# Performance work log

Hardware: AMD Instinct MI355X
Metric: run time of the kernel (lower is better)

Reference implementation:

```python
"""One layer of a hybrid bidirectional encoder trunk applied to two request batches
with the same parameter arrays.

Layer (pre-norm, plain residuals):
  xn = RMSNorm(x)
  [q|k|v|u|Bg|Cg|gate_logits] = xn @ w_in                (one combined projection)
  a  = 2-D neighbourhood attention(q, k, v) over the token grid (8 heads x 64)
  c  = Bg * conv3_depthwise(Cg * u)                        (short gated conv, 512 ch)
  g_a, g_c = sigmoid(gate_logits + b_gate)                 (per-channel, D_MODEL wide)
  x  = x + (g_a * (a @ w_attn_branch) + g_c * (c @ w_conv_branch)) @ w_out
  x  = x + SwiGLU(RMSNorm(x))
y = RMSNorm_final(x)

Inputs : x_prompt (BATCH, SEQ, D_MODEL), x_sample (DEC_BATCH, DEC_SEQ, D_MODEL), weights.
Outputs: (y_prompt (BATCH, SEQ, D_MODEL), y_sample (DEC_BATCH, DEC_SEQ, D_MODEL)).
"""
import jax, jax.numpy as jnp
from jax import lax
import numpy as np

D_MODEL = 1024
BATCH = 8
SEQ = 8192
DEPTH = 1
DEC_BATCH = 2
DEC_SEQ = 8192

GRID_W = 64
N_HEADS = 8
HEAD_DIM = 64
D_ATTN = N_HEADS * HEAD_DIM
D_CONV = 512
CONV_W = 3
WIN_ROWS_MAX = 8
WIN_COLS = 16
COL_BLOCK = 16
KEY_COL_BLOCK = COL_BLOCK + WIN_COLS
N_COL_BLOCKS = GRID_W // COL_BLOCK
N_BRANCHES = 2
D_IN_PROJ = 3 * D_ATTN + 3 * D_CONV + N_BRANCHES * D_MODEL
D_FF = ((8 * D_MODEL + 3 * 256 - 1) // (3 * 256)) * 256
RMS_EPS = 1e-6
NEG_INF = -1e30


def rms_norm(x, g):
    xf = x.astype(jnp.float32)
    y = xf * lax.rsqrt(jnp.mean(xf * xf, axis=-1, keepdims=True) + RMS_EPS)
    return (y * g.astype(jnp.float32)).astype(x.dtype)


def neighbourhood_attention(q, k, v, rpb):
    """q, k, v: (B, L, D_ATTN); rpb: (N_HEADS, 2*WIN_ROWS_MAX-1, 2*WIN_COLS-1).
    Each query attends to the clamped min(8, ROWS) x 16 window of grid neighbours.
    Keys/values are gathered per query grid row: the row band via dynamic_slice,
    then a 32-column key block per 16-column query block, masked to the exact window."""
    bsz, seq_len, _ = q.shape
    rows = seq_len // GRID_W
    wr = min(WIN_ROWS_MAX, rows)
    qg = q.reshape(bsz, rows, N_COL_BLOCKS, COL_BLOCK, N_HEADS, HEAD_DIM)
    kg = k.reshape(bsz, rows, GRID_W, N_HEADS, HEAD_DIM)
    vg = v.reshape(bsz, rows, GRID_W, N_HEADS, HEAD_DIM)

    j = np.arange(N_COL_BLOCKS)
    kcol = np.clip(j * COL_BLOCK - WIN_COLS // 2, 0, GRID_W - KEY_COL_BLOCK)[:, None] + np.arange(KEY_COL_BLOCK)[None, :]
    qcol = j[:, None] * COL_BLOCK + np.arange(COL_BLOCK)[None, :]
    cstart = np.clip(qcol - WIN_COLS // 2, 0, GRID_W - WIN_COLS)
    valid = (kcol[:, None, :] >= cstart[:, :, None]) & (kcol[:, None, :] < cstart[:, :, None] + WIN_COLS)
    col_idx = np.clip(kcol[:, None, :] - qcol[:, :, None] + WIN_COLS - 1, 0, 2 * WIN_COLS - 2)
    valid = jnp.asarray(valid)
    rpb_cols = rpb[:, :, col_idx]
    scale = HEAD_DIM ** -0.5

    def row_step(r):
        rs = jnp.clip(r - wr // 2, 0, rows - wr)
        qb = lax.dynamic_index_in_dim(qg, r, axis=1, keepdims=False)
        kr = lax.dynamic_slice_in_dim(kg, rs, wr, axis=1)
        vr = lax.dynamic_slice_in_dim(vg, rs, wr, axis=1)
        kb = kr[:, :, kcol]
        vb = vr[:, :, kcol]
        s = jnp.einsum('bjqhd,bwjkhd->bhjqwk', qb, kb).astype(jnp.float32) * scale
        ri = rs + jnp.arange(wr) - r + (WIN_ROWS_MAX - 1)
        bias = jnp.take(rpb_cols, ri, axis=1).transpose(0, 2, 3, 1, 4)
        s = s + bias[None].astype(jnp.float32)
        s = jnp.where(valid[None, None, :, :, None, :], s, NEG_INF)
        sh = s.shape
        p = jax.nn.softmax(s.reshape(sh[:4] + (wr * KEY_COL_BLOCK,)), axis=-1).reshape(sh)
        return jnp.einsum('bhjqwk,bwjkhd->bjqhd', p.astype(v.dtype), vb)

    out = lax.map(row_step, jnp.arange(rows))
    return out.transpose(1, 0, 2, 3, 4, 5).reshape(bsz, seq_len, D_ATTN)


def short_conv(z, w):
    """Centred depthwise width-3 convolution over positions. z: (B, L, C), w: (3, C)."""
    zp = jnp.pad(z, ((0, 0), (1, 1), (0, 0)))
    return zp[:, :-2] * w[0] + zp[:, 1:-1] * w[1] + zp[:, 2:] * w[2]


def mixer(xn, w_in, b_gate, rpb, conv_w, w_attn_branch, w_conv_branch, w_out):
    proj = jnp.einsum('bld,de->ble', xn, w_in)
    splits = np.cumsum([D_ATTN, D_ATTN, D_ATTN, D_CONV, D_CONV, D_CONV])
    q, k, v, u, bg, cg, gl = jnp.split(proj, splits, axis=-1)
    a = neighbourhood_attention(q, k, v, rpb)
    c = bg * short_conv(cg * u, conv_w)
    gates = jax.nn.sigmoid(gl + b_gate)
    g_a, g_c = jnp.split(gates, 2, axis=-1)
    merged = g_a * jnp.einsum('ble,ed->bld', a, w_attn_branch) + g_c * jnp.einsum('ble,ed->bld', c, w_conv_branch)
    return jnp.einsum('bld,de->ble', merged, w_out)


def swiglu(xn, w_ffn_in, w_ffn_down):
    h = jnp.einsum('bld,df->blf', xn, w_ffn_in)
    gate, up = jnp.split(h, 2, axis=-1)
    return jnp.einsum('blf,fd->bld', jax.nn.silu(gate) * up, w_ffn_down)


def trunk(x, norm_mix_g, w_in, b_gate, rpb, conv_w, w_attn_branch, w_conv_branch, w_out,
          norm_ffn_g, w_ffn_in, w_ffn_down, norm_final_g):
    for i in range(DEPTH):
        x = x + mixer(rms_norm(x, norm_mix_g[i]), w_in[i], b_gate[i], rpb[i], conv_w[i],
                      w_attn_branch[i], w_conv_branch[i], w_out[i])
        x = x + swiglu(rms_norm(x, norm_ffn_g[i]), w_ffn_in[i], w_ffn_down[i])
    return rms_norm(x, norm_final_g)


def setup_inputs(seed: int = 0) -> dict:
    key = jax.random.key(seed)
    ks = jax.random.split(key, 16)
    f32 = jnp.float32
    n = lambda k, shape, s: jax.random.normal(k, shape, f32) * s
    return {
        "x_prompt": n(ks[0], (BATCH, SEQ, D_MODEL), 1.0),
        "x_sample": n(ks[1], (DEC_BATCH, DEC_SEQ, D_MODEL), 1.0),
        "norm_mix_g": 1.0 + n(ks[2], (DEPTH, D_MODEL), 0.02),
        "w_in": n(ks[3], (DEPTH, D_MODEL, D_IN_PROJ), D_MODEL ** -0.5),
        "b_gate": n(ks[4], (DEPTH, N_BRANCHES * D_MODEL), 0.02),
        "rpb": n(ks[5], (DEPTH, N_HEADS, 2 * WIN_ROWS_MAX - 1, 2 * WIN_COLS - 1), 0.5),
        "conv_w": n(ks[6], (DEPTH, CONV_W, D_CONV), CONV_W ** -0.5),
        "w_attn_branch": n(ks[7], (DEPTH, D_ATTN, D_MODEL), D_ATTN ** -0.5),
        "w_conv_branch": n(ks[8], (DEPTH, D_CONV, D_MODEL), D_CONV ** -0.5),
        "w_out": n(ks[9], (DEPTH, D_MODEL, D_MODEL), D_MODEL ** -0.5),
        "norm_ffn_g": 1.0 + n(ks[10], (DEPTH, D_MODEL), 0.02),
        "w_ffn_in": n(ks[11], (DEPTH, D_MODEL, 2 * D_FF), D_MODEL ** -0.5),
        "w_ffn_down": n(ks[12], (DEPTH, D_FF, D_MODEL), D_FF ** -0.5),
        "norm_final_g": 1.0 + n(ks[13], (D_MODEL,), 0.02),
    }


def reference(x_prompt, x_sample, norm_mix_g, w_in, b_gate, rpb, conv_w, w_attn_branch,
              w_conv_branch, w_out, norm_ffn_g, w_ffn_in, w_ffn_down, norm_final_g):
    y_prompt = trunk(x_prompt, norm_mix_g, w_in, b_gate, rpb, conv_w, w_attn_branch, w_conv_branch,
                     w_out, norm_ffn_g, w_ffn_in, w_ffn_down, norm_final_g)
    y_sample = trunk(x_sample, norm_mix_g, w_in, b_gate, rpb, conv_w, w_attn_branch, w_conv_branch,
                     w_out, norm_ffn_g, w_ffn_in, w_ffn_down, norm_final_g)
    return (y_prompt, y_sample)
```

## Files before the change

### kernel.hip

```cpp
#include <hip/hip_runtime.h>
#include <hip/hip_cooperative_groups.h>
#include <cstdio>
#include <cstdint>
namespace cg = cooperative_groups;

#define DI __device__ __forceinline__
#define LAS __attribute__((address_space(3)))
typedef unsigned short bf16_t;
typedef short bf16x8 __attribute__((ext_vector_type(8)));
typedef short s16x4 __attribute__((ext_vector_type(4)));
typedef float f32x4 __attribute__((ext_vector_type(4)));
typedef float f32x2 __attribute__((ext_vector_type(2)));
typedef unsigned u32x4 __attribute__((ext_vector_type(4)));
typedef unsigned u32x2 __attribute__((ext_vector_type(2)));
typedef __bf16 bf16x2n __attribute__((ext_vector_type(2)));

constexpr int M = 81920, MP = 65536, D = 1024, DA = 512, DFF = 2816, SEQ = 8192;
constexpr int NIN = 5120, NMAIN = 4608;
constexpr float RMS_EPS = 1e-6f, LOG2E = 1.4426950408889634f;
constexpr float QSCALE = 0.125f * LOG2E;
constexpr size_t MiB = 1u << 20;
constexpr size_t WS_WIN = 1 * MiB, WS_WA = 11 * MiB, WS_WC = 12 * MiB, WS_WOUT = 13 * MiB, WS_WFI = 15 * MiB, WS_WFD = 26 * MiB;
constexpr size_t WS_RSQ1 = 32 * MiB, WS_RSQ2 = 38 * MiB;
constexpr size_t WS_G = 44 * MiB, WS_Q = 364 * MiB, WS_K = 444 * MiB, WS_VT = 524 * MiB, WS_UBC = 604 * MiB, WS_XN = 844 * MiB;
constexpr size_t WS_AC = WS_XN, WS_MG = WS_Q, WS_X1B = WS_VT, WS_ACT = WS_G, WS_END = 1004 * MiB;
constexpr int LDS_BYTES = 147456, MISC_OFF = 143360;

DI unsigned pk2(float lo, float hi) { f32x2 v = {lo, hi}; return __builtin_bit_cast(unsigned, __builtin_convertvector(v, bf16x2n)); }
DI float bf_lo(unsigned w) { return __uint_as_float(w << 16); }
DI float bf_hi(unsigned w) { return __uint_as_float(w & 0xffff0000u); }
DI float fast_sigmoid(float v) { return __builtin_amdgcn_rcpf(1.0f + __builtin_amdgcn_exp2f(-v * LOG2E)); }

namespace pg8 {
constexpr int BM = 256, BK = 64, HALF = 128, HTB = HALF * BK * 2, STAGE_BYTES = 8 * HTB, NXCD = 8, WGM = 8;
DI int lds_byte(int r, int c) { const int st = (r >> 4) * 2 + (c >> 5), rr = r & 15, cc = c & 31, ob = rr * 64 + cc * 2; return st * 1024 + (ob ^ (((ob >> 9) & 1) << 5)); }
DI void stage_rc(int b, int& R, int& C) { const int st = b / 1024, sb = b % 1024, swz = sb ^ (((sb >> 9) & 1) << 5); R = (st >> 1) * 16 + swz / 64; C = (st & 1) * 32 + (swz % 64) / 2; }
DI int perm32(int rho) { const int n = rho >> 4, i = rho & 15; return 8 * (i >> 2) + 4 * n + (i & 3); }

struct Unit { int pm, pn; };
struct Gemm { const bf16_t* A; const bf16_t* Bt; int M, N, K, lda; };

struct StaticOrder {
    int nM, nN, nwg, G, c;
    DI void init(int M_, int N_, int G_, int c_) { nM = M_ / BM; nN = N_ / BM; nwg = nM * nN; G = G_; c = c_; }
    DI bool next(int i, Unit& u) const {
        const long L = (long)i * G + c; if (L >= nwg) return false;
        int wgid = (int)L; { const int q = nwg / NXCD, r = nwg % NXCD, xcd = wgid % NXCD, off = wgid / NXCD; wgid = (xcd < r ? xcd * (q + 1) : r * (q + 1) + (xcd - r) * q) + off; }
        const int nig = WGM * nN, gid = wgid / nig, fm = gid * WGM, gsz = (nM - fm) < WGM ? (nM - fm) : WGM;
        u.pm = fm + ((wgid % nig) % gsz); u.pn = (wgid % nig) / gsz; return true;
    }
};

template <class Epi, class Sched, bool ALIGN_EPI>
DI void gemm_phase(LAS unsigned char* lds, const Gemm g, const Sched& S, const Epi& E) {
    const int tid = threadIdx.x, wid = __builtin_amdgcn_readfirstlane(tid >> 6), lane = tid & 63, wr = wid >> 2, wc = wid & 3, fr = lane & 15, fq = lane >> 4;
    const int K = g.K, nt = K / BK, lda = g.lda;
    unsigned voffA[2], voffB[2];
#pragma unroll
    for (int i = 0; i < 2; ++i) { int R, C; stage_rc(tid * 16 + i * 8192, R, C); const int Rb = Epi::PERM ? ((R & ~31) + perm32(R & 31)) : R;
        voffA[i] = (unsigned)(R * lda + C) * 2u; voffB[i] = (unsigned)(Rb * K + C) * 2u; }
    const size_t kstep = (size_t)(BK * 2);
    const size_t hstepA = (size_t)HALF * lda * 2, hstepB = (size_t)HALF * K * 2;
    const size_t tstepA = 2 * hstepA, tstepB = 2 * hstepB;
    const unsigned ldsw = (unsigned)wid * 1024u;
    const int aoff = lds_byte(wr * 64 + fr, fq * 8), boff = lds_byte(wc * 32 + fr, fq * 8);
// ... 9 lines not shown
#define PG8_WAIT_L(n) asm volatile("s_waitcnt lgkmcnt(" #n ")" ::: "memory")
#define PG8_BAR __builtin_amdgcn_s_barrier()
#define PG8_SCHED __builtin_amdgcn_sched_barrier(0)
    Unit cur, nxt; int ui = 0;
    if (!S.next(0, cur)) return;
    f32x4 acc[2][2][4][2];
#pragma unroll
    for (int a = 0; a < 2; ++a)
#pragma unroll
        for (int b = 0; b < 2; ++b)
#pragma unroll
            for (int m = 0; m < 4; ++m)
#pragma unroll
                for (int n = 0; n < 2; ++n) acc[a][b][m][n] = (f32x4){0.f, 0.f, 0.f, 0.f};
    bf16x8 At[4][2], B0[2][2], B1[2][2];
    const char* cA = (const char*)g.A + (size_t)cur.pm * tstepA; const char* cB = (const char*)g.Bt + (size_t)cur.pn * tstepB;
    PG8_STAGE(PG8_SB(0, 0), cB, voffB); PG8_STAGE(PG8_SB(0, 1), cB + hstepB, voffB); PG8_STAGE(PG8_SA(0, 0), cA, voffA); PG8_STAGE(PG8_SA(0, 1), cA + hstepA, voffA);
    if (wr == 1) PG8_BAR;
    PG8_WAIT_V(2); PG8_BAR;
    PG8_STAGE(PG8_SB(1, 0), cB + kstep, voffB); PG8_STAGE(PG8_SA(1, 0), cA + kstep, voffA); PG8_STAGE(PG8_SB(1, 1), cB + hstepB + kstep, voffB);
    PG8_WAIT_V(6); PG8_BAR;
    for (;;) {
        const bool has_next = S.next(ui + 1, nxt);
        const char* nA = has_next ? (const char*)g.A + (size_t)nxt.pm * tstepA : cA; const char* nB = has_next ? (const char*)g.Bt + (size_t)nxt.pn * tstepB : cB;
        for (int t = 0; t < nt; t += 2) {
            const bool last = (t == nt - 2);
            const char* a1 = cA + (size_t)(t + 1) * kstep;
            const char* a2 = last ? nA : cA + (size_t)(t + 2) * kstep; const char* b2 = last ? nB : cB + (size_t)(t + 2) * kstep;
            const char* a3 = a2 + kstep; const char* b3 = b2 + kstep;
            PG8_LDB(B0, 0, 0); PG8_LDB(B1, 0, 1); PG8_SCHED; PG8_LDA(At, 0, 0); PG8_STAGE(PG8_SA(1, 1), a1 + hstepA, voffA);
            PG8_WAIT_V(8); PG8_WAIT_L(0); PG8_BAR; PG8_MMA(0, 0, At, B0); PG8_MMA(0, 1, At, B1); PG8_BAR; PG8_SCHED;
            PG8_LDA(At, 0, 1); PG8_STAGE(PG8_SB(0, 0), b2, voffB); PG8_STAGE(PG8_SB(0, 1), b2 + hstepB, voffB); PG8_STAGE(PG8_SA(0, 0), a2, voffA);
            PG8_WAIT_V(8); PG8_WAIT_L(0); PG8_BAR; PG8_MMA(1, 0, At, B0); PG8_MMA(1, 1, At, B1); PG8_BAR; PG8_SCHED;
            PG8_LDB(B0, 1, 0); PG8_LDB(B1, 1, 1); PG8_SCHED; PG8_LDA(At, 1, 0); PG8_STAGE(PG8_SA(0, 1), a2 + hstepA, voffA);
            PG8_WAIT_V(8); PG8_WAIT_L(0); PG8_BAR; PG8_MMA(0, 0, At, B0); PG8_MMA(0, 1, At, B1); PG8_BAR; PG8_SCHED;
            PG8_LDA(At, 1, 1); PG8_STAGE(PG8_SB(1, 0), b3, voffB); PG8_STAGE(PG8_SB(1, 1), b3 + hstepB, voffB); PG8_STAGE(PG8_SA(1, 0), a3, voffA);
            PG8_WAIT_V(8); PG8_WAIT_L(0); PG8_BAR; PG8_MMA(1, 0, At, B0); PG8_MMA(1, 1, At, B1); PG8_BAR; PG8_SCHED;
        }
        if constexpr (ALIGN_EPI) { if (wr == 0) PG8_BAR; }
        E(acc, cur, wr, wc, fr, fq);
        if (!has_next) break;
#pragma unroll
        for (int a = 0; a < 2; ++a)
#pragma unroll
// ... 11 lines not shown
#undef PG8_SA
#undef PG8_SB
#undef PG8_STAGE
#undef PG8_LDA
#undef PG8_LDB
#undef PG8_MMA
#undef PG8_WAIT_V
#undef PG8_WAIT_L
#undef PG8_BAR
#undef PG8_SCHED
}
}
using pg8::Unit;

struct EpiProj {
    static constexpr bool PERM = true;
    bf16_t *Q, *K, *UBC, *G; const float* bgate;
    DI void operator()(const f32x4 (&acc)[2][2][4][2], const Unit& u, int wr, int wc, int fr, int fq) const {
        const int row0 = u.pm * 256 + wr * 64 + fr, cl = wc * 32 + 8 * fq, pn = u.pn;
        bf16_t* base; int ld; float sc = 1.f; bool gate = false; int gcol = 0;
        if (pn < 2) { base = Q + pn * 256; ld = 512; sc = QSCALE; }
        else if (pn < 4) { base = K + (pn - 2) * 256; ld = 512; }
        else if (pn < 10) { base = UBC + (pn - 4) * 256; ld = 1536; }
        else { base = G + (pn - 10) * 256; ld = 2048; gate = true; gcol = (pn - 10) * 256; }
        f32x4 bv[2][2];
#pragma unroll
        for (int bj = 0; bj < 2; ++bj)
#pragma unroll
            for (int n = 0; n < 2; ++n) bv[bj][n] = gate ? *(const f32x4*)(bgate + gcol + cl + bj * 128 + 4 * n) : (f32x4){0.f, 0.f, 0.f, 0.f};
#pragma unroll
        for (int ai = 0; ai < 2; ++ai)
#pragma unroll
            for (int m = 0; m < 4; ++m) { bf16_t* rowp = base + (size_t)(row0 + ai * 128 + m * 16) * ld + cl;
#pragma unroll
                for (int bj = 0; bj < 2; ++bj) { f32x4 v0 = acc[ai][bj][m][0] + bv[bj][0], v1 = acc[ai][bj][m][1] + bv[bj][1];
                    if (gate) {
#pragma unroll
                        for (int e = 0; e < 4; ++e) { v0[e] = fast_sigmoid(v0[e]); v1[e] = fast_sigmoid(v1[e]); }
                    } else { v0 = v0 * sc; v1 = v1 * sc; }
                    u32x4 w; w.x = pk2(v0[0], v0[1]); w.y = pk2(v0[2], v0[3]); w.z = pk2(v1[0], v1[1]); w.w = pk2(v1[2], v1[3]);
                    *(u32x4*)(rowp + bj * 128) = w; } }
    }
};
struct EpiVT {
    static constexpr bool PERM = true;
    bf16_t* VT;
    DI void operator()(const f32x4 (&acc)[2][2][4][2], const Unit& u, int wr, int wc, int fr, int fq) const {
        const int ch0 = u.pm * 256 + wr * 64 + fr, tokl = u.pn * 256 + wc * 32 + 8 * fq;
#pragma unroll
        for (int ai = 0; ai < 2; ++ai)
#pragma unroll
            for (int m = 0; m < 4; ++m) { const int ch = ch0 + ai * 128 + m * 16, h = ch >> 6, d = ch & 63;
#pragma unroll
                for (int bj = 0; bj < 2; ++bj) { const int tok = tokl + bj * 128, b = tok >> 13, t = tok & 8191, row = t >> 6, col = t & 63;
                    const f32x4 v0 = acc[ai][bj][m][0], v1 = acc[ai][bj][m][1];
                    u32x4 w; w.x = pk2(v0[0], v0[1]); w.y = pk2(v0[2], v0[3]); w.z = pk2(v1[0], v1[1]); w.w = pk2(v1[2], v1[3]);
                    *(u32x4*)(VT + ((((size_t)(b * 8 + h) * 128 + row) * 64 + d) * 64 + col)) = w; } }
    }
};
struct EpiBranch {
    static constexpr bool PERM = true;
    bf16_t* MG; const bf16_t* G; int second;
    DI void operator()(const f32x4 (&acc)[2][2][4][2], const Unit& u, int wr, int wc, int fr, int fq) const {
        const int row0 = u.pm * 256 + wr * 64 + fr, c0 = u.pn * 256 + wc * 32 + 8 * fq;
#pragma unroll
        for (int ai = 0; ai < 2; ++ai) {
            u32x4 gw[4][2], ow[4][2];
#pragma unroll
            for (int m = 0; m < 4; ++m)
#pragma unroll
                for (int bj = 0; bj < 2; ++bj) { const size_t row = (size_t)(row0 + ai * 128 + m * 16); const int c = c0 + bj * 128;
                    gw[m][bj] = *(const u32x4*)(G + row * 2048 + second * 1024 + c);
                    ow[m][bj] = second ? *(const u32x4*)(MG + row * 1024 + c) : (u32x4){0u, 0u, 0u, 0u}; }
#pragma unroll
            for (int m = 0; m < 4; ++m)
#pragma unroll
                for (int bj = 0; bj < 2; ++bj) { const size_t row = (size_t)(row0 + ai * 128 + m * 16); const int c = c0 + bj * 128;
                    const u32x4 g = gw[m][bj], o = ow[m][bj];
                    f32x4 v0 = acc[ai][bj][m][0], v1 = acc[ai][bj][m][1];
                    v0[0] = v0[0] * bf_lo(g.x) + bf_lo(o.x); v0[1] = v0[1] * bf_hi(g.x) + bf_hi(o.x); v0[2] = v0[2] * bf_lo(g.y) + bf_lo(o.y); v0[3] = v0[3] * bf_hi(g.y) + bf_hi(o.y);
                    v1[0] = v1[0] * bf_lo(g.z) + bf_lo(o.z); v1[1] = v1[1] * bf_hi(g.z) + bf_hi(o.z); v1[2] = v1[2] * bf_lo(g.w) + bf_lo(o.w); v1[3] = v1[3] * bf_hi(g.w) + bf_hi(o.w);
                    u32x4 w; w.x = pk2(v0[0], v0[1]); w.y = pk2(v0[2], v0[3]); w.z = pk2(v1[0], v1[1]); w.w = pk2(v1[2], v1[3]);
                    *(u32x4*)(MG + row * 1024 + c) = w; }
        }
    }
};
struct EpiResid {
    static constexpr bool PERM = false;
    const float* xp; const float* xs; float* out; bf16_t* XB; float* RSQ; int inplace;
    DI void operator()(const f32x4 (&acc)[2][2][4][2], const Unit& u, int wr, int wc, int fr, int fq) const {
        const int row0 = u.pm * 256 + wr * 64 + fr, c0 = u.pn * 256 + wc * 32 + 4 * fq;
#pragma unroll
        for (int ai = 0; ai < 2; ++ai) {
            f32x4 xv[4][2][2];
#pragma unroll
            for (int m = 0; m < 4; ++m) { const int row = row0 + ai * 128 + m * 16;
                const float* bp = inplace ? out + (size_t)row * 1024 : (row < MP ? xp + (size_t)row * 1024 : xs + (size_t)(row - MP) * 1024);
#pragma unroll
                for (int bj = 0; bj < 2; ++bj)
#pragma unroll
                    for (int n = 0; n < 2; ++n) xv[m][bj][n] = *(const f32x4*)(bp + c0 + bj * 128 + n * 16); }
#pragma unroll
            for (int m = 0; m < 4; ++m) { const int row = row0 + ai * 128 + m * 16;
                float ss = 0.f;
#pragma unroll
                for (int bj = 0; bj < 2; ++bj)
#pragma unroll
                    for (int n = 0; n < 2; ++n) { const int c = c0 + bj * 128 + n * 16;
                        const f32x4 o = xv[m][bj][n] + acc[ai][bj][m][n];
                        *(f32x4*)(out + (size_t)row * 1024 + c) = o;
                        if (XB) { u32x2 w; w.x = pk2(o[0], o[1]); w.y = pk2(o[2], o[3]); *(u32x2*)(XB + (size_t)row * 1024 + c) = w; }
                        ss += (o[0] * o[0] + o[1] * o[1]) + (o[2] * o[2] + o[3] * o[3]); }
                ss += __shfl_xor(ss, 16); ss += __shfl_xor(ss, 32);
                if (fq == 0) RSQ[(size_t)row * 16 + u.pn * 4 + wc] = ss; }
        }
    }
};
struct EpiFfnIn {
    static constexpr bool PERM = true;
    bf16_t* ACT; const float* RSQ;
    DI void operator()(const f32x4 (&acc)[2][2][4][2], const Unit& u, int wr, int wc, int fr, int fq) const {
        const int row0 = u.pm * 256 + wr * 64 + fr, c0 = u.pn * 128 + wc * 32 + 8 * fq;
        f32x4 pr[2][4];
#pragma unroll
        for (int ai = 0; ai < 2; ++ai)
#pragma unroll
            for (int m = 0; m < 4; ++m) pr[ai][m] = *(const f32x4*)(RSQ + (size_t)(row0 + ai * 128 + m * 16) * 16 + 4 * fq);
#pragma unroll
        for (int ai = 0; ai < 2; ++ai)
#pragma unroll
            for (int m = 0; m < 4; ++m) { const size_t row = (size_t)(row0 + ai * 128 + m * 16);
                const f32x4 q = pr[ai][m];
                float s = (q[0] + q[1]) + (q[2] + q[3]); s += __shfl_xor(s, 16); s += __shfl_xor(s, 32);
// ... 1 lines not shown
                float o[8];
#pragma unroll
                for (int n = 0; n < 2; ++n)
#pragma unroll
                    for (int e = 0; e < 4; ++e) { const float gt = acc[ai][0][m][n][e] * rs, up = acc[ai][1][m][n][e] * rs; o[4 * n + e] = gt * fast_sigmoid(gt) * up; }
                u32x4 w; w.x = pk2(o[0], o[1]); w.y = pk2(o[2], o[3]); w.z = pk2(o[4], o[5]); w.w = pk2(o[6], o[7]);
                *(u32x4*)(ACT + row * DFF + c0) = w; }
    }
};

DI float wave_sum(float v) {
#pragma unroll
    for (int o = 1; o < 64; o <<= 1) v += __shfl_xor(v, o);
    return v;
}
DI void transpose_item(const float* W, int K, int N, int srccol0, const float* ks, bf16_t* WT, int dstrow0, int kb, LAS float* scr, int lane) {
    const int k0 = 64 * kb;
#pragma unroll 8
    for (int i = 0; i < 32; ++i) { const int kk = 2 * i + (lane >> 5); float v = W[(size_t)(k0 + kk) * N + srccol0 + (lane & 31)]; if (ks) v *= ks[k0 + kk]; scr[kk * 33 + (lane & 31)] = v; }
    asm volatile("s_waitcnt lgkmcnt(0)" ::: "memory");
    const int c = lane & 7;
#pragma unroll
    for (int j = 0; j < 4; ++j) { const int n = (lane >> 3) + 8 * j; const LAS float* s = scr + (8 * c) * 33 + n;
        u32x4 o; o.x = pk2(s[0 * 33], s[1 * 33]); o.y = pk2(s[2 * 33], s[3 * 33]); o.z = pk2(s[4 * 33], s[5 * 33]); o.w = pk2(s[6 * 33], s[7 * 33]);
        *(u32x4*)(WT + (size_t)(dstrow0 + n) * K + k0 + 8 * c) = o; }
    asm volatile("s_waitcnt lgkmcnt(0)" ::: "memory");
}

struct Params { const float* in[14]; float* out; unsigned char* ws; int ph_lo, ph_hi; };

DI void p0_prologue(const Params& p, LAS unsigned char* lds, int gw, int NGW, int wave, int lane) {
    unsigned char* ws = p.ws;
    LAS float* scr = (LAS float*)(lds + wave * 16384);
    const float *w_in = p.in[3], *wa = p.in[7], *wc = p.in[8], *wout = p.in[9], *gffn = p.in[10], *wfi = p.in[11], *wfd = p.in[12];
    constexpr int I_IN = 16 * (NIN / 32), I_A = 8 * 32, I_C = 8 * 32, I_O = 16 * 32, I_FI = 16 * (2 * DFF / 32), I_FD = (DFF / 64) * 32;
    constexpr int NITEMS = I_IN + I_A + I_C + I_O + I_FI + I_FD;
    for (int it = gw; it < NITEMS; it += NGW) {
        int r = it;
        if (r < I_IN) { const int nblk = NIN / 32, kb = r / nblk, n0 = 32 * (r % nblk);
            const int src = n0 < 1024 ? n0 : (n0 < NMAIN ? n0 + 512 : n0 - NMAIN + 1024);
            transpose_item(w_in, D, NIN, src, nullptr, (bf16_t*)(ws + WS_WIN), n0, kb, scr, lane); continue; } r -= I_IN;
        if (r < I_A) { transpose_item(wa, DA, D, 32 * (r % 32), nullptr, (bf16_t*)(ws + WS_WA), 32 * (r % 32), r / 32, scr, lane); continue; } r -= I_A;
        if (r < I_C) { transpose_item(wc, DA, D, 32 * (r % 32), nullptr, (bf16_t*)(ws + WS_WC), 32 * (r % 32), r / 32, scr, lane); continue; } r -= I_C;
        if (r < I_O) { transpose_item(wout, D, D, 32 * (r % 32), nullptr, (bf16_t*)(ws + WS_WOUT), 32 * (r % 32), r / 32, scr, lane); continue; } r -= I_O;
        if (r < I_FI) { const int nblk = 2 * DFF / 32, kb = r / nblk, n0 = 32 * (r % nblk);
            const int pn = n0 >> 8, within = n0 & 255, src = (within >> 7) * DFF + 128 * pn + (within & 127);
            transpose_item(wfi, D, 2 * DFF, src, gffn, (bf16_t*)(ws + WS_WFI), n0, kb, scr, lane); continue; } r -= I_FI;
        transpose_item(wfd, DFF, D, 32 * (r % 32), nullptr, (bf16_t*)(ws + WS_WFD), 32 * (r % 32), r / 32, scr, lane);
    }
    const float* gm = p.in[2];
    bf16_t* XN = (bf16_t*)(ws + WS_XN);
    f32x4 gv[4];
#pragma unroll
    for (int j = 0; j < 4; ++j) gv[j] = *((const f32x4*)gm + lane + 64 * j);
    for (int row = 2 * gw; row < M; row += 2 * NGW) {
        const float* xrow = row < MP ? p.in[0] + (size_t)row * D : p.in[1] + (size_t)(row - MP) * D;
        const f32x4* xr = (const f32x4*)xrow + lane;
        f32x4 v[2][4]; float s0 = 0.f, s1 = 0.f;
// ... 158 lines not shown
        for (int i = 0; i < 6; ++i)
#pragma unroll
            for (int e = 0; e < 4; ++e) { z[i][2 * e] = bf_lo(uu[i][e]) * bf_lo(gg[i][e]); z[i][2 * e + 1] = bf_hi(uu[i][e]) * bf_hi(gg[i][e]); }
#pragma unroll
        for (int i = 0; i < 4; ++i) { float o[8];
#pragma unroll
            for (int e = 0; e < 4; ++e) {
                o[2 * e]     = bf_lo(bg[i][e]) * (wt[0][2 * e] * z[i][2 * e] + wt[1][2 * e] * z[i + 1][2 * e] + wt[2][2 * e] * z[i + 2][2 * e]);
                o[2 * e + 1] = bf_hi(bg[i][e]) * (wt[0][2 * e + 1] * z[i][2 * e + 1] + wt[1][2 * e + 1] * z[i + 1][2 * e + 1] + wt[2][2 * e + 1] * z[i + 2][2 * e + 1]); }
            u32x4 w; w.x = pk2(o[0], o[1]); w.y = pk2(o[2], o[3]); w.z = pk2(o[4], o[5]); w.w = pk2(o[6], o[7]);
            *(u32x4*)(AC + (size_t)(tok0 + i) * 1024 + 512 + c8) = w; }
    }
}

DI void p7_final(const Params& p, int gw, int NGW, int lane) {
    const float* RSQ = (const float*)(p.ws + WS_RSQ2); const float* gf = p.in[13];
    f32x4 gv[4];
#pragma unroll
    for (int j = 0; j < 4; ++j) gv[j] = *((const f32x4*)gf + lane + 64 * j);
    for (int row = 2 * gw; row < M; row += 2 * NGW) {
        float s = lane < 32 ? RSQ[(size_t)row * 16 + lane] : 0.f;
#pragma unroll
        for (int o = 1; o < 16; o <<= 1) s += __shfl_xor(s, o);
        const float sa = __shfl(s, 0), sb = __shfl(s, 16);
        const float rs0 = 1.0f / sqrtf(sa * (1.0f / D) + RMS_EPS), rs1 = 1.0f / sqrtf(sb * (1.0f / D) + RMS_EPS);
        f32x4* xr = (f32x4*)(p.out + (size_t)row * D) + lane;
        f32x4 v[2][4];
#pragma unroll
        for (int j = 0; j < 4; ++j) { v[0][j] = xr[64 * j]; v[1][j] = xr[256 + 64 * j]; }
#pragma unroll
        for (int j = 0; j < 4; ++j) { xr[64 * j] = v[0][j] * rs0 * gv[j]; xr[256 + 64 * j] = v[1][j] * rs1 * gv[j]; }
    }
}


#define XB_TMO      128
#define XB_XCNT(j)  (256  + 64 * (j))
#define XB_XSUB(j)  (1280 + 64 * (j))
#define XB_XGEN(j)  (2304 + 64 * (j))
#define XB_TOP      3328
#define XB_TOPGEN   3392
#define XCD_BAR_WORDS 3456
#define XB_SPIN_CAP (1u << 18)
DI unsigned xb_ld(unsigned* p)              { return __hip_atomic_load(p, __ATOMIC_RELAXED, __HIP_MEMORY_SCOPE_AGENT); }
DI unsigned xb_add(unsigned* p, unsigned v) { return __hip_atomic_fetch_add(p, v, __ATOMIC_RELAXED, __HIP_MEMORY_SCOPE_AGENT); }
DI unsigned xb_xcc_id() { return (unsigned)__builtin_amdgcn_s_getreg((3 << 11) | 20) & 0xFu; }
#define XB_SPIN(cond, bar) do { unsigned _sp = 0; while (cond) { __builtin_amdgcn_s_sleep(1); \
    if ((++_sp & 255u) == 0u) { if (xb_ld(&(bar)[XB_TMO])) break; if (_sp > XB_SPIN_CAP) { atomicAdd(&(bar)[XB_TMO], 1u); break; } } } } while (0)
struct XcdBarrier { unsigned* bar; unsigned x; volatile LAS unsigned* st; };
// ... 42 lines not shown
        }
    }
    __syncthreads();
}

__global__ void __launch_bounds__(512, 2) fwd_megakernel(Params p) {
    extern __shared__ __attribute__((aligned(16))) unsigned char lds_raw[];
    LAS unsigned char* lds = (LAS unsigned char*)lds_raw;
    cg::grid_group grid = cg::this_grid();
    const int tid = threadIdx.x, lane = tid & 63, wave = __builtin_amdgcn_readfirstlane(tid >> 6);
    const int G = gridDim.x, bx = blockIdx.x;
    const int gw = bx * 8 + wave, NGW = G * 8;
    unsigned char* ws = p.ws;
    const int lo = p.ph_lo, hi = p.ph_hi;
#define IN(k) (lo <= (k) && (k) < hi)
#define SEAM(k) do { if (IN(k) && IN((k) + 1)) { if ((k) == 0) grid.sync(); else xcd_barrier(xbar); } } while (0)
    volatile LAS unsigned* misc = (volatile LAS unsigned*)(lds + MISC_OFF);
    if (tid < 16) misc[tid] = 0u;
    __syncthreads();
    const XcdBarrier xbar = xcd_barrier_post((unsigned*)ws, misc + 8);
    bf16_t* XN = (bf16_t*)(ws + WS_XN); bf16_t* Wt_in = (bf16_t*)(ws + WS_WIN);

    if (IN(0)) { p0_prologue(p, lds, gw, NGW, wave, lane); }
    SEAM(0);
    if (IN(1)) {
        { pg8::Gemm g{XN, Wt_in, M, NMAIN, D, D}; pg8::StaticOrder S; S.init(M, NMAIN, G, bx);
          EpiProj E{(bf16_t*)(ws + WS_Q), (bf16_t*)(ws + WS_K), (bf16_t*)(ws + WS_UBC), (bf16_t*)(ws + WS_G), p.in[4]};
          pg8::gemm_phase<EpiProj, pg8::StaticOrder, true>(lds, g, S, E); }
        { pg8::Gemm g{Wt_in + (size_t)NMAIN * D, XN, DA, M, D, D}; pg8::StaticOrder S; S.init(DA, M, G, bx);
          EpiVT E{(bf16_t*)(ws + WS_VT)};
          pg8::gemm_phase<EpiVT, pg8::StaticOrder, true>(lds, g, S, E); }
    }
    SEAM(1);
    if (IN(2)) { p2_conv(p, bx * 512 + tid, G * 512); p2_attention(p, lds, tid, wave, lane, G, bx); __syncthreads(); }
    SEAM(2);
    if (IN(3)) {
        { pg8::Gemm g{(bf16_t*)(ws + WS_AC), (bf16_t*)(ws + WS_WA), M, D, DA, D}; pg8::StaticOrder S; S.init(M, D, G, bx);
          EpiBranch E{(bf16_t*)(ws + WS_MG), (const bf16_t*)(ws + WS_G), 0};
          pg8::gemm_phase<EpiBranch, pg8::StaticOrder, true>(lds, g, S, E); }
        { pg8::Gemm g{(bf16_t*)(ws + WS_AC) + DA, (bf16_t*)(ws + WS_WC), M, D, DA, D}; pg8::StaticOrder S; S.init(M, D, G, bx);
          EpiBranch E{(bf16_t*)(ws + WS_MG), (const bf16_t*)(ws + WS_G), 1};
          pg8::gemm_phase<EpiBranch, pg8::StaticOrder, true>(lds, g, S, E); }
    }
    SEAM(3);
    if (IN(4)) {
        pg8::Gemm g{(bf16_t*)(ws + WS_MG), (bf16_t*)(ws + WS_WOUT), M, D, D, D}; pg8::StaticOrder S; S.init(M, D, G, bx);
        EpiResid E{p.in[0], p.in[1], p.out, (bf16_t*)(ws + WS_X1B), (float*)(ws + WS_RSQ1), 0};
        pg8::gemm_phase<EpiResid, pg8::StaticOrder, true>(lds, g, S, E);
    }
    SEAM(4);
    if (IN(5)) {
        pg8::Gemm g{(bf16_t*)(ws + WS_X1B), (bf16_t*)(ws + WS_WFI), M, 2 * DFF, D, D}; pg8::StaticOrder S; S.init(M, 2 * DFF, G, bx);
        EpiFfnIn E{(bf16_t*)(ws + WS_ACT), (const float*)(ws + WS_RSQ1)};
        pg8::gemm_phase<EpiFfnIn, pg8::StaticOrder, true>(lds, g, S, E);
    }
    SEAM(5);
    if (IN(6)) {
        pg8::Gemm g{(bf16_t*)(ws + WS_ACT), (bf16_t*)(ws + WS_WFD), M, D, DFF, DFF}; pg8::StaticOrder S; S.init(M, D, G, bx);
        EpiResid E{nullptr, nullptr, p.out, nullptr, (float*)(ws + WS_RSQ2), 1};
        pg8::gemm_phase<EpiResid, pg8::StaticOrder, true>(lds, g, S, E);
    }
    SEAM(6);
    if (IN(7)) { p7_final(p, gw, NGW, lane); }
#undef IN
#undef SEAM
}

extern "C" void kernel_launch(void* const* d_in, const int* in_sizes, int n_in, void* d_out, int out_size, void* d_ws, size_t ws_size, hipStream_t stream) {
    static int grid_blocks = 0;
    if (grid_blocks == 0) {
        if (n_in != 14 || in_sizes[0] != MP * D || in_sizes[1] != (M - MP) * D || out_size != M * D || ws_size < WS_END) {
            fprintf(stderr, "kernel_launch: unexpected shapes / workspace (n_in %d, ws %zu); nothing launched\n", n_in, ws_size); grid_blocks = -1; return; }
        int dev = 0, cus = 0, per_cu = 0;
        (void)hipGetDevice(&dev);
        (void)hipDeviceGetAttribute(&cus, hipDeviceAttributeMultiprocessorCount, dev);
        (void)hipFuncSetAttribute((const void*)fwd_megakernel, hipFuncAttributeMaxDynamicSharedMemorySize, LDS_BYTES);
        (void)hipOccupancyMaxActiveBlocksPerMultiprocessor(&per_cu, (const void*)fwd_megakernel, 512, LDS_BYTES);
        (void)hipGetLastError();
// ... 13 lines not shown
```

Measured before the change: 3.095 ms.

## Merge branch GEMMs via gate-ratio mid-K scaling, quantize gates, keep residual in bf16

Several changes land together. The Q/K/U/G projection and the V-transpose GEMM now share one scheduler, so both kinds of tile run in a single phase. The two branch GEMMs become one K=1024 GEMM: the gates are stored as 8-bit values, and halfway through K the partial accumulator is rescaled by g_a/g_c, with g_c applied in the epilogue. The residual stream is kept only in bf16 (X1B) instead of being written and re-read in fp32, and the final norm reads from bf16. The first seam's grid.sync is replaced by the XCD barrier. These cut passes and memory traffic, but they lower precision (8-bit gates, a bf16 residual, and rounding from the ratio rescale), and correctness now depends on the first seam's ordering guarantees.

```diff
diff --git a/kernel.hip b/kernel.hip
--- a/kernel.hip
+++ b/kernel.hip
@@ -37,7 +37,7 @@
 DI void stage_rc(int b, int& R, int& C) { const int st = b / 1024, sb = b % 1024, swz = sb ^ (((sb >> 9) & 1) << 5); R = (st >> 1) * 16 + swz / 64; C = (st & 1) * 32 + (swz % 64) / 2; }
 DI int perm32(int rho) { const int n = rho >> 4, i = rho & 15; return 8 * (i >> 2) + 4 * n + (i & 3); }
 
-struct Unit { int pm, pn; };
+struct Unit { int pm, pn, kind; };
 struct Gemm { const bf16_t* A; const bf16_t* Bt; int M, N, K, lda; };
 
 struct StaticOrder {
@@ -47,8 +47,21 @@
         const long L = (long)i * G + c; if (L >= nwg) return false;
         int wgid = (int)L; { const int q = nwg / NXCD, r = nwg % NXCD, xcd = wgid % NXCD, off = wgid / NXCD; wgid = (xcd < r ? xcd * (q + 1) : r * (q + 1) + (xcd - r) * q) + off; }
         const int nig = WGM * nN, gid = wgid / nig, fm = gid * WGM, gsz = (nM - fm) < WGM ? (nM - fm) : WGM;
-        u.pm = fm + ((wgid % nig) % gsz); u.pn = (wgid % nig) / gsz; return true;
-    }
+        u.pm = fm + ((wgid % nig) % gsz); u.pn = (wgid % nig) / gsz; u.kind = 0; return true;
+    }
+    DI const char* a_ptr(const Gemm& g, const Unit& u, size_t tstepA) const { return (const char*)g.A + (size_t)u.pm * tstepA; }
+    DI const char* b_ptr(const Gemm& g, const Unit& u, size_t tstepB) const { return (const char*)g.Bt + (size_t)u.pn * tstepB; }
+};
+struct DualOrder {
+    StaticOrder s0, s1; const bf16_t* A1; const bf16_t* Bt1;
+    DI bool next(int i, Unit& u) const {
+        const long L = (long)i * s0.G + s0.c;
+        if (L < s0.nwg) return s0.next(i, u);
+        const long L1 = L - s0.nwg; if (L1 >= s1.nwg) return false;
+        StaticOrder t = s1; t.c = (int)(L1 % s1.G); const bool ok = t.next((int)(L1 / s1.G), u); u.kind = 1; return ok;
+    }
+    DI const char* a_ptr(const Gemm& g, const Unit& u, size_t tstepA) const { return (const char*)(u.kind ? A1 : g.A) + (size_t)u.pm * tstepA; }
+    DI const char* b_ptr(const Gemm& g, const Unit& u, size_t tstepB) const { return (const char*)(u.kind ? Bt1 : g.Bt) + (size_t)u.pn * tstepB; }
 };
 
 template <class Epi, class Sched, bool ALIGN_EPI>
@@ -88,7 +101,7 @@
 #pragma unroll
                 for (int n = 0; n < 2; ++n) acc[a][b][m][n] = (f32x4){0.f, 0.f, 0.f, 0.f};
     bf16x8 At[4][2], B0[2][2], B1[2][2];
-    const char* cA = (const char*)g.A + (size_t)cur.pm * tstepA; const char* cB = (const char*)g.Bt + (size_t)cur.pn * tstepB;
+    const char* cA = S.a_ptr(g, cur, tstepA); const char* cB = S.b_ptr(g, cur, tstepB);
     PG8_STAGE(PG8_SB(0, 0), cB, voffB); PG8_STAGE(PG8_SB(0, 1), cB + hstepB, voffB); PG8_STAGE(PG8_SA(0, 0), cA, voffA); PG8_STAGE(PG8_SA(0, 1), cA + hstepA, voffA);
     if (wr == 1) PG8_BAR;
     PG8_WAIT_V(2); PG8_BAR;
@@ -96,12 +109,13 @@
     PG8_WAIT_V(6); PG8_BAR;
     for (;;) {
         const bool has_next = S.next(ui + 1, nxt);
-        const char* nA = has_next ? (const char*)g.A + (size_t)nxt.pm * tstepA : cA; const char* nB = has_next ? (const char*)g.Bt + (size_t)nxt.pn * tstepB : cB;
+        const char* nA = has_next ? S.a_ptr(g, nxt, tstepA) : cA; const char* nB = has_next ? S.b_ptr(g, nxt, tstepB) : cB;
         for (int t = 0; t < nt; t += 2) {
             const bool last = (t == nt - 2);
             const char* a1 = cA + (size_t)(t + 1) * kstep;
             const char* a2 = last ? nA : cA + (size_t)(t + 2) * kstep; const char* b2 = last ? nB : cB + (size_t)(t + 2) * kstep;
             const char* a3 = a2 + kstep; const char* b3 = b2 + kstep;
+            if constexpr (Epi::MID) { if (t == (nt >> 1)) E.mid(acc, cur, wr, wc, fr, fq); }
             PG8_LDB(B0, 0, 0); PG8_LDB(B1, 0, 1); PG8_SCHED; PG8_LDA(At, 0, 0); PG8_STAGE(PG8_SA(1, 1), a1 + hstepA, voffA);
             PG8_WAIT_V(8); PG8_WAIT_L(0); PG8_BAR; PG8_MMA(0, 0, At, B0); PG8_MMA(0, 1, At, B1); PG8_BAR; PG8_SCHED;
             PG8_LDA(At, 0, 1); PG8_STAGE(PG8_SB(0, 0), b2, voffB); PG8_STAGE(PG8_SB(0, 1), b2 + hstepB, voffB); PG8_STAGE(PG8_SA(0, 0), a2, voffA);
@@ -143,6 +157,7 @@
 using pg8::Unit;
 
 struct EpiProj {
+    static constexpr bool MID = false;
     static constexpr bool PERM = true;
     bf16_t *Q, *K, *UBC, *G; const float* bgate;
     DI void operator()(const f32x4 (&acc)[2][2][4][2], const Unit& u, int wr, int wc, int fr, int fq) const {
@@ -151,7 +166,7 @@
         if (pn < 2) { base = Q + pn * 256; ld = 512; sc = QSCALE; }
         else if (pn < 4) { base = K + (pn - 2) * 256; ld = 512; }
         else if (pn < 10) { base = UBC + (pn - 4) * 256; ld = 1536; }
-        else { base = G + (pn - 10) * 256; ld = 2048; gate = true; gcol = (pn - 10) * 256; }
+        else { base = G; ld = 0; gate = true; gcol = (pn - 10) * 256; }
         f32x4 bv[2][2];
 #pragma unroll
         for (int bj = 0; bj < 2; ++bj)
@@ -164,14 +179,18 @@
 #pragma unroll
                 for (int bj = 0; bj < 2; ++bj) { f32x4 v0 = acc[ai][bj][m][0] + bv[bj][0], v1 = acc[ai][bj][m][1] + bv[bj][1];
                     if (gate) {
-#pragma unroll
-                        for (int e = 0; e < 4; ++e) { v0[e] = fast_sigmoid(v0[e]); v1[e] = fast_sigmoid(v1[e]); }
-                    } else { v0 = v0 * sc; v1 = v1 * sc; }
-                    u32x4 w; w.x = pk2(v0[0], v0[1]); w.y = pk2(v0[2], v0[3]); w.z = pk2(v1[0], v1[1]); w.w = pk2(v1[2], v1[3]);
-                    *(u32x4*)(rowp + bj * 128) = w; } }
+                        unsigned q0[4], q1[4];
+#pragma unroll
+                        for (int e = 0; e < 4; ++e) { q0[e] = (unsigned)fmaxf(fast_sigmoid(v0[e]) * 255.0f + 0.5f, 1.0f); q1[e] = (unsigned)fmaxf(fast_sigmoid(v1[e]) * 255.0f + 0.5f, 1.0f); }
+                        u32x2 w; w.x = q0[0] | (q0[1] << 8) | (q0[2] << 16) | (q0[3] << 24); w.y = q1[0] | (q1[1] << 8) | (q1[2] << 16) | (q1[3] << 24);
+                        *(u32x2*)((unsigned char*)G + (size_t)(row0 + ai * 128 + m * 16) * 2048 + gcol + cl + bj * 128) = w;
+                    } else { v0 = v0 * sc; v1 = v1 * sc;
+                        u32x4 w; w.x = pk2(v0[0], v0[1]); w.y = pk2(v0[2], v0[3]); w.z = pk2(v1[0], v1[1]); w.w = pk2(v1[2], v1[3]);
+                        *(u32x4*)(rowp + bj * 128) = w; } } }
     }
 };
 struct EpiVT {
+    static constexpr bool MID = false;
     static constexpr bool PERM = true;
     bf16_t* VT;
     DI void operator()(const f32x4 (&acc)[2][2][4][2], const Unit& u, int wr, int wc, int fr, int fq) const {
@@ -187,48 +206,84 @@
                     *(u32x4*)(VT + ((((size_t)(b * 8 + h) * 128 + row) * 64 + d) * 64 + col)) = w; } }
     }
 };
-struct EpiBranch {
-    static constexpr bool PERM = true;
-    bf16_t* MG; const bf16_t* G; int second;
+struct EpiP1 {
+    static constexpr bool PERM = true, MID = false;
+    EpiProj ep; EpiVT ev;
+    DI void operator()(const f32x4 (&acc)[2][2][4][2], const Unit& u, int wr, int wc, int fr, int fq) const { if (u.kind) ev(acc, u, wr, wc, fr, fq); else ep(acc, u, wr, wc, fr, fq); }
+};
+struct EpiMerge {
+    static constexpr bool PERM = true, MID = true;
+    bf16_t* MG; const unsigned char* G;
+    DI void mid(f32x4 (&acc)[2][2][4][2], const Unit& u, int wr, int wc, int fr, int fq) const {
+        int row0 = u.pm * 256 + wr * 64 + fr, c0 = u.pn * 256 + wc * 32 + 8 * fq;
+        asm volatile("" : "+v"(row0), "+v"(c0));
+#pragma unroll
+        for (int ai = 0; ai < 2; ++ai) {
+            u32x2 ga[4][2], gc[4][2];
+#pragma unroll
+            for (int m = 0; m < 4; ++m)
+#pragma unroll
+                for (int bj = 0; bj < 2; ++bj) { const unsigned char* gp = G + (size_t)(row0 + ai * 128 + m * 16) * 2048 + c0 + bj * 128;
+                    ga[m][bj] = *(const u32x2*)gp; gc[m][bj] = *(const u32x2*)(gp + 1024); }
+#pragma unroll
+            for (int m = 0; m < 4; ++m)
+#pragma unroll
+                for (int bj = 0; bj < 2; ++bj) { const u32x2 a = ga[m][bj], c = gc[m][bj];
+#pragma unroll
+                    for (int e = 0; e < 4; ++e) {
+                        acc[ai][bj][m][0][e] *= (float)((a.x >> (8 * e)) & 0xffu) * __builtin_amdgcn_rcpf((float)((c.x >> (8 * e)) & 0xffu));
+                        acc[ai][bj][m][1][e] *= (float)((a.y >> (8 * e)) & 0xffu) * __builtin_amdgcn_rcpf((float)((c.y >> (8 * e)) & 0xffu)); } }
+            asm volatile("" ::: "memory");
+        }
+    }
     DI void operator()(const f32x4 (&acc)[2][2][4][2], const Unit& u, int wr, int wc, int fr, int fq) const {
         const int row0 = u.pm * 256 + wr * 64 + fr, c0 = u.pn * 256 + wc * 32 + 8 * fq;
-#pragma unroll
-        for (int ai = 0; ai < 2; ++ai) {
-            u32x4 gw[4][2], ow[4][2];
+        constexpr float I255 = 1.0f / 255.0f;
+        u32x2 gc[2][4][2];
+#pragma unroll
+        for (int ai = 0; ai < 2; ++ai)
 #pragma unroll
             for (int m = 0; m < 4; ++m)
 #pragma unroll
-                for (int bj = 0; bj < 2; ++bj) { const size_t row = (size_t)(row0 + ai * 128 + m * 16); const int c = c0 + bj * 128;
-                    gw[m][bj] = *(const u32x4*)(G + row * 2048 + second * 1024 + c);
-                    ow[m][bj] = second ? *(const u32x4*)(MG + row * 1024 + c) : (u32x4){0u, 0u, 0u, 0u}; }
+                for (int bj = 0; bj < 2; ++bj) gc[ai][m][bj] = *(const u32x2*)(G + (size_t)(row0 + ai * 128 + m * 16) * 2048 + 1024 + c0 + bj * 128);
+#pragma unroll
+        for (int ai = 0; ai < 2; ++ai)
 #pragma unroll
             for (int m = 0; m < 4; ++m)
 #pragma unroll
-                for (int bj = 0; bj < 2; ++bj) { const size_t row = (size_t)(row0 + ai * 128 + m * 16); const int c = c0 + bj * 128;
-                    const u32x4 g = gw[m][bj], o = ow[m][bj];
+                for (int bj = 0; bj < 2; ++bj) { const u32x2 c = gc[ai][m][bj];
                     f32x4 v0 = acc[ai][bj][m][0], v1 = acc[ai][bj][m][1];
-                    v0[0] = v0[0] * bf_lo(g.x) + bf_lo(o.x); v0[1] = v0[1] * bf_hi(g.x) + bf_hi(o.x); v0[2] = v0[2] * bf_lo(g.y) + bf_lo(o.y); v0[3] = v0[3] * bf_hi(g.y) + bf_hi(o.y);
-                    v1[0] = v1[0] * bf_lo(g.z) + bf_lo(o.z); v1[1] = v1[1] * bf_hi(g.z) + bf_hi(o.z); v1[2] = v1[2] * bf_lo(g.w) + bf_lo(o.w); v1[3] = v1[3] * bf_hi(g.w) + bf_hi(o.w);
+#pragma unroll
+                    for (int e = 0; e < 4; ++e) { v0[e] *= (float)((c.x >> (8 * e)) & 0xffu) * I255; v1[e] *= (float)((c.y >> (8 * e)) & 0xffu) * I255; }
                     u32x4 w; w.x = pk2(v0[0], v0[1]); w.y = pk2(v0[2], v0[3]); w.z = pk2(v1[0], v1[1]); w.w = pk2(v1[2], v1[3]);
-                    *(u32x4*)(MG + row * 1024 + c) = w; }
-        }
+                    *(u32x4*)(MG + (size_t)(row0 + ai * 128 + m * 16) * 1024 + c0 + bj * 128) = w; }
     }
 };
 struct EpiResid {
+    static constexpr bool MID = false;
     static constexpr bool PERM = false;
-    const float* xp; const float* xs; float* out; bf16_t* XB; float* RSQ; int inplace;
+    const float* xp; const float* xs; bf16_t* XB; float* RSQ; int inplace;
     DI void operator()(const f32x4 (&acc)[2][2][4][2], const Unit& u, int wr, int wc, int fr, int fq) const {
         const int row0 = u.pm * 256 + wr * 64 + fr, c0 = u.pn * 256 + wc * 32 + 4 * fq;
 #pragma unroll
         for (int ai = 0; ai < 2; ++ai) {
             f32x4 xv[4][2][2];
-#pragma unroll
-            for (int m = 0; m < 4; ++m) { const int row = row0 + ai * 128 + m * 16;
-                const float* bp = inplace ? out + (size_t)row * 1024 : (row < MP ? xp + (size_t)row * 1024 : xs + (size_t)(row - MP) * 1024);
-#pragma unroll
-                for (int bj = 0; bj < 2; ++bj)
-#pragma unroll
-                    for (int n = 0; n < 2; ++n) xv[m][bj][n] = *(const f32x4*)(bp + c0 + bj * 128 + n * 16); }
+            if (inplace) {
+#pragma unroll
+                for (int m = 0; m < 4; ++m) { const bf16_t* bp = XB + (size_t)(row0 + ai * 128 + m * 16) * 1024 + c0;
+#pragma unroll
+                    for (int bj = 0; bj < 2; ++bj)
+#pragma unroll
+                        for (int n = 0; n < 2; ++n) { const u32x2 w = *(const u32x2*)(bp + bj * 128 + n * 16); xv[m][bj][n] = (f32x4){bf_lo(w.x), bf_hi(w.x), bf_lo(w.y), bf_hi(w.y)}; } }
+            } else {
+#pragma unroll
+                for (int m = 0; m < 4; ++m) { const int row = row0 + ai * 128 + m * 16;
+                    const float* bp = (row < MP ? xp + (size_t)row * 1024 : xs + (size_t)(row - MP) * 1024) + c0;
+#pragma unroll
+                    for (int bj = 0; bj < 2; ++bj)
+#pragma unroll
+                        for (int n = 0; n < 2; ++n) xv[m][bj][n] = *(const f32x4*)(bp + bj * 128 + n * 16); }
+            }
 #pragma unroll
             for (int m = 0; m < 4; ++m) { const int row = row0 + ai * 128 + m * 16;
                 float ss = 0.f;
@@ -237,8 +292,7 @@
 #pragma unroll
                     for (int n = 0; n < 2; ++n) { const int c = c0 + bj * 128 + n * 16;
                         const f32x4 o = xv[m][bj][n] + acc[ai][bj][m][n];
-                        *(f32x4*)(out + (size_t)row * 1024 + c) = o;
-                        if (XB) { u32x2 w; w.x = pk2(o[0], o[1]); w.y = pk2(o[2], o[3]); *(u32x2*)(XB + (size_t)row * 1024 + c) = w; }
+                        u32x2 w; w.x = pk2(o[0], o[1]); w.y = pk2(o[2], o[3]); *(u32x2*)(XB + (size_t)row * 1024 + c) = w;
                         ss += (o[0] * o[0] + o[1] * o[1]) + (o[2] * o[2] + o[3] * o[3]); }
                 ss += __shfl_xor(ss, 16); ss += __shfl_xor(ss, 32);
                 if (fq == 0) RSQ[(size_t)row * 16 + u.pn * 4 + wc] = ss; }
@@ -246,6 +300,7 @@
     }
 };
 struct EpiFfnIn {
+    static constexpr bool MID = false;
     static constexpr bool PERM = true;
     bf16_t* ACT; const float* RSQ;
     DI void operator()(const f32x4 (&acc)[2][2][4][2], const Unit& u, int wr, int wc, int fr, int fq) const {
@@ -277,7 +332,8 @@
     for (int o = 1; o < 64; o <<= 1) v += __shfl_xor(v, o);
     return v;
 }
-DI void transpose_item(const float* W, int K, int N, int srccol0, const float* ks, bf16_t* WT, int dstrow0, int kb, LAS float* scr, int lane) {
+DI void transpose_item(const float* W, int K, int N, int srccol0, const float* ks, bf16_t* WT, int dstrow0, int kb, LAS float* scr, int lane, int ldw = 0, int koff = 0) {
+    if (ldw == 0) ldw = K;
     const int k0 = 64 * kb;
 #pragma unroll 8
     for (int i = 0; i < 32; ++i) { const int kk = 2 * i + (lane >> 5); float v = W[(size_t)(k0 + kk) * N + srccol0 + (lane & 31)]; if (ks) v *= ks[k0 + kk]; scr[kk * 33 + (lane & 31)] = v; }
@@ -286,7 +342,7 @@
 #pragma unroll
     for (int j = 0; j < 4; ++j) { const int n = (lane >> 3) + 8 * j; const LAS float* s = scr + (8 * c) * 33 + n;
         u32x4 o; o.x = pk2(s[0 * 33], s[1 * 33]); o.y = pk2(s[2 * 33], s[3 * 33]); o.z = pk2(s[4 * 33], s[5 * 33]); o.w = pk2(s[6 * 33], s[7 * 33]);
-        *(u32x4*)(WT + (size_t)(dstrow0 + n) * K + k0 + 8 * c) = o; }
+        *(u32x4*)(WT + (size_t)(dstrow0 + n) * ldw + koff + k0 + 8 * c) = o; }
     asm volatile("s_waitcnt lgkmcnt(0)" ::: "memory");
 }
 
@@ -303,8 +359,8 @@
         if (r < I_IN) { const int nblk = NIN / 32, kb = r / nblk, n0 = 32 * (r % nblk);
             const int src = n0 < 1024 ? n0 : (n0 < NMAIN ? n0 + 512 : n0 - NMAIN + 1024);
             transpose_item(w_in, D, NIN, src, nullptr, (bf16_t*)(ws + WS_WIN), n0, kb, scr, lane); continue; } r -= I_IN;
-        if (r < I_A) { transpose_item(wa, DA, D, 32 * (r % 32), nullptr, (bf16_t*)(ws + WS_WA), 32 * (r % 32), r / 32, scr, lane); continue; } r -= I_A;
-        if (r < I_C) { transpose_item(wc, DA, D, 32 * (r % 32), nullptr, (bf16_t*)(ws + WS_WC), 32 * (r % 32), r / 32, scr, lane); continue; } r -= I_C;
+        if (r < I_A) { transpose_item(wa, DA, D, 32 * (r % 32), nullptr, (bf16_t*)(ws + WS_WA), 32 * (r % 32), r / 32, scr, lane, D, 0); continue; } r -= I_A;
+        if (r < I_C) { transpose_item(wc, DA, D, 32 * (r % 32), nullptr, (bf16_t*)(ws + WS_WA), 32 * (r % 32), r / 32, scr, lane, D, DA); continue; } r -= I_C;
         if (r < I_O) { transpose_item(wout, D, D, 32 * (r % 32), nullptr, (bf16_t*)(ws + WS_WOUT), 32 * (r % 32), r / 32, scr, lane); continue; } r -= I_O;
         if (r < I_FI) { const int nblk = 2 * DFF / 32, kb = r / nblk, n0 = 32 * (r % nblk);
             const int pn = n0 >> 8, within = n0 & 255, src = (within >> 7) * DFF + 128 * pn + (within & 127);
@@ -493,25 +549,29 @@
 }
 
 DI void p7_final(const Params& p, int gw, int NGW, int lane) {
-    const float* RSQ = (const float*)(p.ws + WS_RSQ2); const float* gf = p.in[13];
-    f32x4 gv[4];
-#pragma unroll
-    for (int j = 0; j < 4; ++j) gv[j] = *((const f32x4*)gf + lane + 64 * j);
+    const float* RSQ = (const float*)(p.ws + WS_RSQ2); const float* gf = p.in[13]; const bf16_t* XB = (const bf16_t*)(p.ws + WS_X1B);
+    f32x4 gv[2][2];
+#pragma unroll
+    for (int hh = 0; hh < 2; ++hh) { gv[hh][0] = *(const f32x4*)(gf + hh * 512 + 8 * lane); gv[hh][1] = *(const f32x4*)(gf + hh * 512 + 8 * lane + 4); }
     for (int row = 2 * gw; row < M; row += 2 * NGW) {
         float s = lane < 32 ? RSQ[(size_t)row * 16 + lane] : 0.f;
 #pragma unroll
         for (int o = 1; o < 16; o <<= 1) s += __shfl_xor(s, o);
         const float sa = __shfl(s, 0), sb = __shfl(s, 16);
-        const float rs0 = 1.0f / sqrtf(sa * (1.0f / D) + RMS_EPS), rs1 = 1.0f / sqrtf(sb * (1.0f / D) + RMS_EPS);
-        f32x4* xr = (f32x4*)(p.out + (size_t)row * D) + lane;
-        f32x4 v[2][4];
-#pragma unroll
-        for (int j = 0; j < 4; ++j) { v[0][j] = xr[64 * j]; v[1][j] = xr[256 + 64 * j]; }
-#pragma unroll
-        for (int j = 0; j < 4; ++j) { xr[64 * j] = v[0][j] * rs0 * gv[j]; xr[256 + 64 * j] = v[1][j] * rs1 * gv[j]; }
-    }
-}
-
+        float rs[2]; rs[0] = 1.0f / sqrtf(sa * (1.0f / D) + RMS_EPS); rs[1] = 1.0f / sqrtf(sb * (1.0f / D) + RMS_EPS);
+        u32x4 v[2][2];
+#pragma unroll
+        for (int rr = 0; rr < 2; ++rr)
+#pragma unroll
+            for (int hh = 0; hh < 2; ++hh) v[rr][hh] = *(const u32x4*)(XB + (size_t)(row + rr) * D + hh * 512 + 8 * lane);
+#pragma unroll
+        for (int rr = 0; rr < 2; ++rr)
+#pragma unroll
+            for (int hh = 0; hh < 2; ++hh) { const u32x4 w = v[rr][hh]; float* op = p.out + (size_t)(row + rr) * D + hh * 512 + 8 * lane;
+                *(f32x4*)op = (f32x4){bf_lo(w.x), bf_hi(w.x), bf_lo(w.y), bf_hi(w.y)} * rs[rr] * gv[hh][0];
+                *(f32x4*)(op + 4) = (f32x4){bf_lo(w.z), bf_hi(w.z), bf_lo(w.w), bf_hi(w.w)} * rs[rr] * gv[hh][1]; }
+    }
+}
 
 #define XB_TMO      128
 #define XB_XCNT(j)  (256  + 64 * (j))
@@ -584,7 +644,7 @@
     unsigned char* ws = p.ws;
     const int lo = p.ph_lo, hi = p.ph_hi;
 #define IN(k) (lo <= (k) && (k) < hi)
-#define SEAM(k) do { if (IN(k) && IN((k) + 1)) { if ((k) == 0) grid.sync(); else xcd_barrier(xbar); } } while (0)
+#define SEAM(k) do { if (IN(k) && IN((k) + 1)) xcd_barrier(xbar); } while (0)
     volatile LAS unsigned* misc = (volatile LAS unsigned*)(lds + MISC_OFF);
     if (tid < 16) misc[tid] = 0u;
     __syncthreads();
@@ -594,28 +654,23 @@
     if (IN(0)) { p0_prologue(p, lds, gw, NGW, wave, lane); }
     SEAM(0);
     if (IN(1)) {
-        { pg8::Gemm g{XN, Wt_in, M, NMAIN, D, D}; pg8::StaticOrder S; S.init(M, NMAIN, G, bx);
-          EpiProj E{(bf16_t*)(ws + WS_Q), (bf16_t*)(ws + WS_K), (bf16_t*)(ws + WS_UBC), (bf16_t*)(ws + WS_G), p.in[4]};
-          pg8::gemm_phase<EpiProj, pg8::StaticOrder, true>(lds, g, S, E); }
-        { pg8::Gemm g{Wt_in + (size_t)NMAIN * D, XN, DA, M, D, D}; pg8::StaticOrder S; S.init(DA, M, G, bx);
-          EpiVT E{(bf16_t*)(ws + WS_VT)};
-          pg8::gemm_phase<EpiVT, pg8::StaticOrder, true>(lds, g, S, E); }
+        pg8::Gemm g{XN, Wt_in, M, NMAIN, D, D};
+        pg8::DualOrder S; S.s0.init(M, NMAIN, G, bx); S.s1.init(DA, M, G, bx); S.A1 = Wt_in + (size_t)NMAIN * D; S.Bt1 = XN;
+        EpiP1 E{EpiProj{(bf16_t*)(ws + WS_Q), (bf16_t*)(ws + WS_K), (bf16_t*)(ws + WS_UBC), (bf16_t*)(ws + WS_G), p.in[4]}, EpiVT{(bf16_t*)(ws + WS_VT)}};
+        pg8::gemm_phase<EpiP1, pg8::DualOrder, true>(lds, g, S, E);
     }
     SEAM(1);
     if (IN(2)) { p2_conv(p, bx * 512 + tid, G * 512); p2_attention(p, lds, tid, wave, lane, G, bx); __syncthreads(); }
     SEAM(2);
     if (IN(3)) {
-        { pg8::Gemm g{(bf16_t*)(ws + WS_AC), (bf16_t*)(ws + WS_WA), M, D, DA, D}; pg8::StaticOrder S; S.init(M, D, G, bx);
-          EpiBranch E{(bf16_t*)(ws + WS_MG), (const bf16_t*)(ws + WS_G), 0};
-          pg8::gemm_phase<EpiBranch, pg8::StaticOrder, true>(lds, g, S, E); }
-        { pg8::Gemm g{(bf16_t*)(ws + WS_AC) + DA, (bf16_t*)(ws + WS_WC), M, D, DA, D}; pg8::StaticOrder S; S.init(M, D, G, bx);
-          EpiBranch E{(bf16_t*)(ws + WS_MG), (const bf16_t*)(ws + WS_G), 1};
-          pg8::gemm_phase<EpiBranch, pg8::StaticOrder, true>(lds, g, S, E); }
+        pg8::Gemm g{(bf16_t*)(ws + WS_AC), (bf16_t*)(ws + WS_WA), M, D, D, D}; pg8::StaticOrder S; S.init(M, D, G, bx);
+        EpiMerge E{(bf16_t*)(ws + WS_MG), (const unsigned char*)(ws + WS_G)};
+        pg8::gemm_phase<EpiMerge, pg8::StaticOrder, true>(lds, g, S, E);
     }
     SEAM(3);
     if (IN(4)) {
         pg8::Gemm g{(bf16_t*)(ws + WS_MG), (bf16_t*)(ws + WS_WOUT), M, D, D, D}; pg8::StaticOrder S; S.init(M, D, G, bx);
-        EpiResid E{p.in[0], p.in[1], p.out, (bf16_t*)(ws + WS_X1B), (float*)(ws + WS_RSQ1), 0};
+        EpiResid E{p.in[0], p.in[1], (bf16_t*)(ws + WS_X1B), (float*)(ws + WS_RSQ1), 0};
         pg8::gemm_phase<EpiResid, pg8::StaticOrder, true>(lds, g, S, E);
     }
     SEAM(4);
@@ -627,11 +682,12 @@
     SEAM(5);
     if (IN(6)) {
         pg8::Gemm g{(bf16_t*)(ws + WS_ACT), (bf16_t*)(ws + WS_WFD), M, D, DFF, DFF}; pg8::StaticOrder S; S.init(M, D, G, bx);
-        EpiResid E{nullptr, nullptr, p.out, nullptr, (float*)(ws + WS_RSQ2), 1};
+        EpiResid E{nullptr, nullptr, (bf16_t*)(ws + WS_X1B), (float*)(ws + WS_RSQ2), 1};
         pg8::gemm_phase<EpiResid, pg8::StaticOrder, true>(lds, g, S, E);
     }
     SEAM(6);
     if (IN(7)) { p7_final(p, gw, NGW, lane); }
+    if (p.ph_hi > 1000) grid.sync();
 #undef IN
 #undef SEAM
 }
```

Result: faster. 2.919 ms (-5.7%).
